# Kernel tuning notes

Measured on AMD Instinct MI355X. Metric: run time of the kernel, lower is better.

The kernel has to match this reference:

```python
import jax, jax.numpy as jnp
from jax import lax

D_MODEL = 1024
BATCH = 8
SEQ = 4096
DEPTH = 4

GRID_W = 64
CTX_LEN = 256
HEAD_DIM = 64
A_HEADS = 6
A_W = A_HEADS * HEAD_DIM
W_LORA = 64
A_LORA = 64
G_LORA = 128
A_COLS = 3 * A_W + W_LORA + A_LORA + G_LORA
B_GROUPS = 4
B_W = B_GROUPS * HEAD_DIM
CHUNK = 128
B_COLS = 2 * B_W
C_HEADS = 6
C_KV_HEADS = 2
C_GROUP = C_HEADS // C_KV_HEADS
C_W = C_HEADS * HEAD_DIM
C_KV_W = C_KV_HEADS * HEAD_DIM
C_COLS = C_W + 2 * C_KV_W
Q_BLOCK = 128
ROPE_THETA = 10000.0
ROPE_PAIRS = HEAD_DIM // 4
MIX_W = A_W + B_W + C_W
IN_COLS = A_COLS + B_COLS + C_COLS
D_FF = -(-8 * D_MODEL // (3 * 256)) * 256
NORM_EPS = 1e-6
GN_EPS = 64e-5


def rmsnorm(x, g):
    xf = x.astype(jnp.float32)
    y = xf * lax.rsqrt(jnp.mean(xf * xf, axis=-1, keepdims=True) + NORM_EPS)
    return (y * g.astype(jnp.float32)).astype(x.dtype)


def modulate(h, shift, scale):
    return h * (1 + scale) + shift


def swiglu(h, w1, w2):
    gate, up = jnp.split(h @ w1, 2, axis=-1)
    return (jax.nn.silu(gate) * up) @ w2


def short_conv3(z, w):
    zp = jnp.pad(z, ((0, 0), (1, 1), (0, 0)))
    return zp[:, :-2] * w[0] + zp[:, 1:-1] * w[1] + zp[:, 2:] * w[2]


def rope1d(x, ang):
    half = x.shape[-1] // 2
    cos = jnp.cos(ang).astype(x.dtype)
    sin = jnp.sin(ang).astype(x.dtype)
    x1, x2 = x[..., :half], x[..., half:]
    return jnp.concatenate([x1 * cos - x2 * sin, x2 * cos + x1 * sin], axis=-1)


def rope2d(x, ang_row, ang_col):
    half = HEAD_DIM // 2
    return jnp.concatenate([rope1d(x[..., :half], ang_row[None, :, None, :]),
                            rope1d(x[..., half:], ang_col[None, :, None, :])], axis=-1)


def heads(t):
    return t.reshape(t.shape[:-1] + (t.shape[-1] // HEAD_DIM, HEAD_DIM))


def rwkv_prepare(zA, conv, w0, w_up, a0, a_up, g_up, k_k, k_a):
    zA = short_conv3(zA, conv)
    r, k, v, wd, ad, gd = jnp.split(
        zA, [A_W, 2 * A_W, 3 * A_W, 3 * A_W + W_LORA, 3 * A_W + W_LORA + A_LORA], axis=-1)
    w_pre = (w0[:, None, None, :] + jnp.einsum('btr,drc->dbtc', jnp.tanh(wd), w_up)).astype(jnp.float32)
    decay = jnp.exp(-jnp.exp(-jax.nn.softplus(-w_pre) - 0.5))
    a = jax.nn.sigmoid(a0[:, None, None, :] + jnp.einsum('btr,drc->dbtc', ad, a_up))
    g = jax.nn.sigmoid(gd) @ g_up
    kk = heads(k * k_k).astype(jnp.float32)
    kk = kk / jnp.maximum(jnp.sqrt(jnp.sum(kk * kk, axis=-1, keepdims=True)), 1e-12)
    k_dir = k[None] * (1 + (a - 1) * k_a)
    return heads(r), heads(decay), heads(k_dir), heads(v), kk, heads(a), g


def _two_dirs(fwd, bwd):
    return jnp.moveaxis(jnp.stack([fwd, jnp.flip(bwd, axis=1)]).astype(jnp.float32), 2, 0)


def rwkv_scan(r, decay, k_dir, v, kk, a, state0):
    def step(S, inp):
        r_t, w_t, k_t, v_t, kk_t, a_t = inp
        sa = jnp.einsum('dbhij,dbhj->dbhi', S, -kk_t)
        S = S * w_t[..., None, :] + sa[..., :, None] * (kk_t * a_t)[..., None, :] + v_t[..., :, None] * k_t[..., None, :]
        return S, jnp.einsum('dbhij,dbhj->dbhi', S, r_t)
    xs = (_two_dirs(r, r), _two_dirs(decay[0], decay[1]), _two_dirs(k_dir[0], k_dir[1]),
          _two_dirs(v, v), _two_dirs(kk, kk), _two_dirs(a[0], a[1]))
    S, y = lax.scan(step, state0, xs)
    y = jnp.moveaxis(y, 0, 2)
    return y[0] + jnp.flip(y[1], axis=1), S


def rwkv_output(y_sum, r, k_dir, v, g, r_k, ln_g, ln_b, dtype):
    mu = jnp.mean(y_sum, axis=-1, keepdims=True)
    var = jnp.mean(jnp.square(y_sum - mu), axis=-1, keepdims=True)
    yn = ((y_sum - mu) * lax.rsqrt(var + GN_EPS)).reshape(y_sum.shape[:2] + (A_W,))
    yn = yn * ln_g.astype(jnp.float32) + ln_b.astype(jnp.float32)
    bonus = jnp.sum((r[None] * k_dir * r_k).astype(jnp.float32), axis=(0, -1))[..., None] * v.astype(jnp.float32)
    out = (yn + bonus.reshape(yn.shape)) * g.astype(jnp.float32)
    return out.astype(dtype)


def spatial_gate(zB, norm_g, sg_w, sg_b):
    zB = jax.nn.gelu(zB)
    u, v = jnp.split(zB, 2, axis=-1)
    n_b, t = v.shape[:2]
    v = rmsnorm(v.reshape(n_b, t, B_GROUPS, HEAD_DIM), norm_g.reshape(B_GROUPS, HEAD_DIM))
    v = v.reshape(n_b, t // CHUNK, CHUNK, B_GROUPS, HEAD_DIM)
    mixed = jnp.einsum('gpq,bnqgc->bnpgc', sg_w, v) + sg_b.T[:, :, None]
    return u * mixed.reshape(n_b, t, B_W)


def _split_qkv(zC):
    q, k, v = jnp.split(zC, [C_W, C_W + C_KV_W], axis=-1)
    return heads(q), heads(k), heads(v)


def _attend(q, keys, vals):
    s = jnp.einsum('bqhgd,bkhd->bhgqk', q, keys).astype(jnp.float32) * (HEAD_DIM ** -0.5)
    p = jax.nn.softmax(s, axis=-1).astype(vals.dtype)
    return jnp.einsum('bhgqk,bkhd->bqhgd', p, vals)


def gqa_attention(zC, zCc, q_g, k_g, ang_row, ang_col, need_ctx_out):
    q, k, v = _split_qkv(zC)
    qc, kc, vc = _split_qkv(zCc)
    q = rope2d(rmsnorm(q, q_g), ang_row, ang_col)
    k = rope2d(rmsnorm(k, k_g), ang_row, ang_col)
    kc = rmsnorm(kc, k_g)
    k_all = jnp.concatenate([k, kc], axis=1)
    v_all = jnp.concatenate([v, vc], axis=1)
    n_b, t = q.shape[:2]
    qb = q.reshape(n_b, t // Q_BLOCK, Q_BLOCK, C_KV_HEADS, C_GROUP, HEAD_DIM).swapaxes(0, 1)
    o = lax.map(lambda qblk: _attend(qblk, k_all, v_all), qb)
    o = o.swapaxes(0, 1).reshape(n_b, t, C_W)
    oc = None
    if need_ctx_out:
        qc = rmsnorm(qc, q_g).reshape(qc.shape[:2] + (C_KV_HEADS, C_GROUP, HEAD_DIM))
        oc = _attend(qc, kc, vc).reshape(qc.shape[:2] + (C_W,))
    return o, oc


def hybrid_layer(x, xc, c_act, cc_act, ang_row, ang_col, need_ctx_out,
                 n1, n2, ada_w, ada_b, w_in, conv, w0, w_up, a0, a_up, g_up, k_k, k_a, r_k,
                 ln_g, ln_b, sg_norm, sg_w, sg_b, q_g, k_g, w_out, w1, w2):
    sh1, sc1, g1, sh2, sc2, g2 = jnp.split((c_act @ ada_w + ada_b)[:, None, :], 6, axis=-1)
    shc1, scc1, gc1, shc2, scc2, gc2 = jnp.split(cc_act @ ada_w + ada_b, 6, axis=-1)
    z = modulate(rmsnorm(x, n1), sh1, sc1) @ w_in
    zc = modulate(rmsnorm(xc, n1), shc1, scc1) @ w_in
    zA, zB, zC = jnp.split(z, [A_COLS, A_COLS + B_COLS], axis=-1)
    zAc, zBc, zCc = jnp.split(zc, [A_COLS, A_COLS + B_COLS], axis=-1)

    pa = (conv, w0, w_up, a0, a_up, g_up, k_k, k_a)
    rc, dc, kdc, vcc, kkc, ac, gcA = rwkv_prepare(zAc, *pa)
    state0 = jnp.zeros((2, x.shape[0], A_HEADS, HEAD_DIM, HEAD_DIM), jnp.float32)
    yc, state_ctx = rwkv_scan(rc, dc, kdc, vcc, kkc, ac, state0)
    r, d, kd, v, kk, a, gA = rwkv_prepare(zA, *pa)
    y, _ = rwkv_scan(r, d, kd, v, kk, a, state_ctx)
    oA = rwkv_output(y, r, kd, v, gA, r_k, ln_g, ln_b, x.dtype)
    oB = spatial_gate(zB, sg_norm, sg_w, sg_b)
    oC, oCc = gqa_attention(zC, zCc, q_g, k_g, ang_row, ang_col, need_ctx_out)

    x = x + g1 * (jnp.concatenate([oA, oB, oC], axis=-1) @ w_out)
    x = x + g2 * swiglu(modulate(rmsnorm(x, n2), sh2, sc2), w1, w2)
    if need_ctx_out:
        oAc = rwkv_output(yc, rc, kdc, vcc, gcA, r_k, ln_g, ln_b, xc.dtype)
        oBc = spatial_gate(zBc, sg_norm, sg_w, sg_b)
        xc = xc + gc1 * (jnp.concatenate([oAc, oBc, oCc], axis=-1) @ w_out)
        xc = xc + gc2 * swiglu(modulate(rmsnorm(xc, n2), shc2, scc2), w1, w2)
    return x, xc


def setup_inputs(seed: int = 0) -> dict:
    key = jax.random.key(seed)
    ks = jax.random.split(key, 32)
    f32 = jnp.float32

    def nrm(k, shape, scale):
        return jax.random.normal(k, shape, f32) * scale

    conv_base = jnp.array([0.25, 0.8, 0.25], f32)[None, :, None]
    return {
        "x": nrm(ks[0], (BATCH, SEQ, D_MODEL), 1.0),
        "c": nrm(ks[1], (BATCH, D_MODEL), 1.0),
        "ctx": nrm(ks[2], (BATCH, CTX_LEN, D_MODEL), 1.0),
        "c_ctx": nrm(ks[3], (D_MODEL,), 1.0),
        "norm1_g": 1.0 + nrm(ks[4], (DEPTH, D_MODEL), 0.05),
        "norm2_g": 1.0 + nrm(ks[5], (DEPTH, D_MODEL), 0.05),
        "ada_w": nrm(ks[6], (DEPTH, D_MODEL, 6 * D_MODEL), 0.5 * D_MODEL ** -0.5),
        "ada_b": nrm(ks[7], (DEPTH, 6 * D_MODEL), 0.02),
        "w_in": nrm(ks[8], (DEPTH, D_MODEL, IN_COLS), D_MODEL ** -0.5),
        "rwkv_conv": conv_base + nrm(ks[9], (DEPTH, 3, A_COLS), 0.05),
        "rwkv_w0": jax.random.uniform(ks[10], (DEPTH, 2, A_W), f32, -5.0, 0.5),
        "rwkv_w_up": nrm(ks[11], (DEPTH, 2, W_LORA, A_W), 0.5 * W_LORA ** -0.5),
        "rwkv_a0": nrm(ks[12], (DEPTH, 2, A_W), 0.5),
        "rwkv_a_up": nrm(ks[13], (DEPTH, 2, A_LORA, A_W), 0.5 * A_LORA ** -0.5),
        "rwkv_g_up": nrm(ks[14], (DEPTH, G_LORA, A_W), G_LORA ** -0.5),
        "rwkv_k_k": 0.85 + nrm(ks[15], (DEPTH, A_W), 0.05),
        "rwkv_k_a": 1.0 + nrm(ks[16], (DEPTH, A_W), 0.05),
        "rwkv_r_k": nrm(ks[17], (DEPTH, A_HEADS, HEAD_DIM), 0.1),
        "rwkv_ln_g": 1.0 + nrm(ks[18], (DEPTH, A_W), 0.05),
        "rwkv_ln_b": nrm(ks[19], (DEPTH, A_W), 0.02),
        "sg_norm_g": 1.0 + nrm(ks[20], (DEPTH, B_W), 0.05),
        "sg_w": nrm(ks[21], (DEPTH, B_GROUPS, CHUNK, CHUNK), CHUNK ** -0.5),
        "sg_b": 1.0 + nrm(ks[22], (DEPTH, B_GROUPS, CHUNK), 0.05),
        "q_norm_g": 1.0 + nrm(ks[23], (DEPTH, HEAD_DIM), 0.05),
        "k_norm_g": 1.0 + nrm(ks[24], (DEPTH, HEAD_DIM), 0.05),
        "w_out": nrm(ks[25], (DEPTH, MIX_W, D_MODEL), MIX_W ** -0.5),
        "ffn_w1": nrm(ks[26], (DEPTH, D_MODEL, 2 * D_FF), D_MODEL ** -0.5),
        "ffn_w2": nrm(ks[27], (DEPTH, D_FF, D_MODEL), D_FF ** -0.5),
        "final_norm_g": 1.0 + nrm(ks[28], (D_MODEL,), 0.05),
    }


def reference(x, c, ctx, c_ctx, norm1_g, norm2_g, ada_w, ada_b, w_in, rwkv_conv, rwkv_w0, rwkv_w_up,
              rwkv_a0, rwkv_a_up, rwkv_g_up, rwkv_k_k, rwkv_k_a, rwkv_r_k, rwkv_ln_g, rwkv_ln_b,
              sg_norm_g, sg_w, sg_b, q_norm_g, k_norm_g, w_out, ffn_w1, ffn_w2, final_norm_g):
    n_tok = x.shape[1]
    ROWS = n_tok // GRID_W
    row = jnp.repeat(jnp.arange(ROWS, dtype=jnp.float32), GRID_W)
    col = jnp.tile(jnp.arange(GRID_W, dtype=jnp.float32), ROWS)
    inv_freq = ROPE_THETA ** (-jnp.arange(ROPE_PAIRS, dtype=jnp.float32) / ROPE_PAIRS)
    ang_row = row[:, None] * inv_freq[None, :]
    ang_col = col[:, None] * inv_freq[None, :]
    c_act = jax.nn.silu(c)
    cc_act = jax.nn.silu(c_ctx)
# ... rest of the reference not shown
```

## Files before the change

kernel.hip:

```cpp
#include <hip/hip_runtime.h>
#include <hip/hip_bf16.h>
#include <hip/hip_cooperative_groups.h>
#include <cstdio>
namespace cg = cooperative_groups;

typedef __attribute__((ext_vector_type(8))) short bf16x8;
typedef __attribute__((ext_vector_type(4))) float f32x4;
typedef unsigned short u16;
typedef __attribute__((ext_vector_type(2))) float float2v;

#define DEV __device__ __forceinline__
DEV int tid_l() { int t = threadIdx.x; asm volatile("" : "+v"(t)); return t; }
DEV int bid_l() { int b = blockIdx.x; asm volatile("" : "+s"(b)); return b; }

constexpr int DM = 1024, NBATCH = 8, SEQ = 4096, DEPTH = 4, CTXL = 256;
constexpr int MC = NBATCH * CTXL;
constexpr int ML = NBATCH * SEQ;
constexpr int MT = MC + ML;
constexpr int INC = 2560, DFF = 2816;
constexpr int NMT = MT / 128;
#ifndef PROBE_MASK
#define PROBE_MASK 0
#endif
#define SCAN_REP 1
#define ATT_REP 1
#define SG_REP 1

struct P {
  const float *x, *c, *ctx, *c_ctx, *n1g, *n2g, *ada_w, *ada_b, *w_in, *conv, *w0, *w_up, *a0, *a_up, *g_up,
      *k_k, *k_a, *r_k, *ln_g, *ln_b, *sgn, *sg_w, *sg_b, *q_g, *k_g, *w_out, *w1, *w2, *fng;
  float* out;
  u16 *wIn, *wOut, *w1t, *w2t, *wUpT, *aUpT, *gUpT, *sgW;
  float *mods, *rope;
  int* cnt;
  float* xc;
  u16 *act, *z, *h, *vTl, *vTc;
  float *y, *bonus, *invn;
};

typedef __attribute__((ext_vector_type(2))) __bf16 bf16x2v;
typedef __attribute__((ext_vector_type(2))) float f32x2v;
DEV unsigned pk2(float a, float b) {
  f32x2v v = {a, b};
  bf16x2v r = __builtin_convertvector(v, bf16x2v);
  return *(unsigned*)&r;
}
DEV u16 f2bf(float f) { return (u16)(pk2(f, 0.f) & 0xffffu); }
DEV float bf2f(u16 h) { return __uint_as_float(((unsigned)h) << 16); }
DEV float sigmoidf_(float x) { return __builtin_amdgcn_rcpf(1.f + __expf(-x)); }
DEV float siluf_(float x) { return x * __builtin_amdgcn_rcpf(1.f + __expf(-x)); }
DEV float geluf_(float x) {
  float u = 0.7978845608028654f * (x + 0.044715f * x * x * x);
  return 0.5f * x * (1.f + tanhf(u));
}
DEV int swz(int r, int ch) { return r * 128 + ((ch ^ ((r >> 1) & 7)) << 4); }

template <int CTRL>
DEV float dppf(float v) {
  return __int_as_float(__builtin_amdgcn_update_dpp(0, __float_as_int(v), CTRL, 0xF, 0xF, false));
}
DEV float red16_sum(float v) {
  v += dppf<0xB1>(v);
  v += dppf<0x4E>(v);
  v += dppf<0x141>(v);
  v += dppf<0x140>(v);
  return v;
}
DEV float red16_max(float v) {
  v = fmaxf(v, dppf<0xB1>(v));
  v = fmaxf(v, dppf<0x4E>(v));
  v = fmaxf(v, dppf<0x141>(v));
  v = fmaxf(v, dppf<0x140>(v));
  return v;
}
DEV float wave_sum(float v) {
#pragma unroll
  for (int o = 32; o >= 1; o >>= 1) v += __shfl_xor(v, o);
  return v;
}
DEV f32x4 mfma16(bf16x8 a, bf16x8 b, f32x4 c) { return __builtin_amdgcn_mfma_f32_16x16x32_bf16(a, b, c, 0, 0, 0); }

DEV void tr_tile(const float* __restrict__ src, u16* __restrict__ dst, int K, int N, int kt, int nt, bool il, float* lds) {
  const int tid = tid_l();
  const int k0 = kt * 64, n0 = nt * 64;
  {
    const int c = tid & 63, r0 = tid >> 6;
#pragma unroll 4
    for (int i = 0; i < 16; ++i) {
      int r = r0 + i * 4;
      lds[r * 65 + c] = src[(size_t)(k0 + r) * N + n0 + c];
// ... 115 lines not shown
#pragma unroll
        for (int i = 0; i < 4; ++i) v[u][i] = *(const float4*)(src + i * 256 + lane * 4);
      }
    }
#pragma unroll
    for (int u = 0; u < 4; ++u) {
      const int r = r0 + u * nw;
      if (r < MT) {
        const int s = r < MC ? 8 : (r - MC) >> 12;
        const float* md = p.mods + ((size_t)l * 9 + s) * 6144;
        float ss = 0.f;
#pragma unroll
        for (int i = 0; i < 4; ++i) ss += v[u][i].x * v[u][i].x + v[u][i].y * v[u][i].y + v[u][i].z * v[u][i].z + v[u][i].w * v[u][i].w;
        ss = wave_sum(ss);
        const float rstd = rsqrtf(ss * (1.f / DM) + 1e-6f);
#pragma unroll
        for (int i = 0; i < 4; ++i) {
          const int c = i * 256 + lane * 4;
          float4 gg = *(const float4*)(g + c);
          float4 sh = *(const float4*)(md + shoff + c);
          float4 sc = *(const float4*)(md + scoff + c);
          float o0 = v[u][i].x * rstd * gg.x * (1.f + sc.x) + sh.x;
          float o1 = v[u][i].y * rstd * gg.y * (1.f + sc.y) + sh.y;
          float o2 = v[u][i].z * rstd * gg.z * (1.f + sc.z) + sh.z;
          float o3 = v[u][i].w * rstd * gg.w * (1.f + sc.w) + sh.w;
          uint2 o;
          o.x = pk2(o0, o1);
          o.y = pk2(o2, o3);
          *(uint2*)(p.act + (size_t)r * DM + c) = o;
        }
      }
    }
  }
}

DEV void final_norm(const P& p) {
  const int tid = tid_l();
  const int lane = tid & 63;
  const int gw = bid_l() * 4 + (tid >> 6), nw = gridDim.x * 4;
  for (int r0 = gw; r0 < ML; r0 += 4 * nw) {
    float4 v[4][4];
#pragma unroll
    for (int u = 0; u < 4; ++u) {
      const int r = r0 + u * nw;
      if (r < ML) {
#pragma unroll
        for (int i = 0; i < 4; ++i) v[u][i] = *(const float4*)(p.out + (size_t)r * DM + i * 256 + lane * 4);
      }
    }
#pragma unroll
    for (int u = 0; u < 4; ++u) {
      const int r = r0 + u * nw;
      if (r < ML) {
        float ss = 0.f;
#pragma unroll
        for (int i = 0; i < 4; ++i) ss += v[u][i].x * v[u][i].x + v[u][i].y * v[u][i].y + v[u][i].z * v[u][i].z + v[u][i].w * v[u][i].w;
        ss = wave_sum(ss);
        const float rstd = rsqrtf(ss * (1.f / DM) + 1e-6f);
#pragma unroll
        for (int i = 0; i < 4; ++i) {
          const int c = i * 256 + lane * 4;
          float4 gg = *(const float4*)(p.fng + c);
          float4 o;
          o.x = v[u][i].x * rstd * gg.x;
          o.y = v[u][i].y * rstd * gg.y;
          o.z = v[u][i].z * rstd * gg.z;
          o.w = v[u][i].w * rstd * gg.w;
          *(float4*)(p.out + (size_t)r * DM + c) = o;
        }
      }
    }
  }
}

enum { EPI_Z = 0, EPI_RES = 1, EPI_SWIGLU = 2 };

template <int EPI>
DEV void gemm_phase(const P& p, int l, const u16* __restrict__ A, int lda, const u16* __restrict__ Bt, int K, int NT,
                           int mt_lo, int goff, char* smem, int dry = 0) {
  const int tid = tid_l(), lane = tid & 63, wid = tid >> 6, wr = wid >> 1, wc = wid & 1, l15 = lane & 15, quad = lane >> 4;
  const int nmt = NMT - mt_lo;
  const int nk = K / 64;
  const int npn = NT >> 2;
  const int npatch = (nmt >> 4) * npn;
  const int tmax = ((npatch + 7) >> 3) * 512;
#define G_MAP(T, OK, M0, N0)                                                                        \
  {                                                                                                 \
    const int xcd_ = (T)&7, sidx_ = (T) >> 3;                                                       \
    const int gp_ = (sidx_ >> 6) * 8 + xcd_;                                                        \
    OK = (T) < tmax && gp_ < npatch;                                                                \
    const int within_ = sidx_ & 63;                                                                 \
    M0 = (mt_lo + (gp_ / npn) * 16 + (within_ & 15)) * 128;                                         \
    N0 = ((gp_ % npn) * 4 + (within_ >> 4)) * 128;                                                  \
  }
  uint4 xa0, xa1, xa2, xa3, xb0, xb1, xb2, xb3, ya0, ya1, ya2, ya3, yb0, yb1, yb2, yb3;
  int t = bid_l();
  bool have;
  int m0, n0;
  G_MAP(t, have, m0, n0);
  const u16* Ag = A + (size_t)(m0 + (tid >> 3)) * lda + (tid & 7) * 8;
  const u16* Bg = Bt + (size_t)(n0 + (tid >> 3)) * K + (tid & 7) * 8;
  bool primed = false;
  while (have) {
    f32x4 acc[4][4];
#pragma unroll
    for (int i = 0; i < 4; ++i)
#pragma unroll
      for (int j = 0; j < 4; ++j) acc[i][j] = f32x4{0.f, 0.f, 0.f, 0.f};
#define G_GL(P, KT)                                                          \
    {                                                                        \
      const int k0_ = (KT)*64;                                               \
      P##a0 = *(const uint4*)(Ag + k0_);                                     \
      P##b0 = *(const uint4*)(Bg + k0_);                                     \
      P##a1 = *(const uint4*)(Ag + (size_t)32 * lda + k0_);                  \
      P##b1 = *(const uint4*)(Bg + (size_t)32 * K + k0_);                    \
      P##a2 = *(const uint4*)(Ag + (size_t)64 * lda + k0_);                  \
      P##b2 = *(const uint4*)(Bg + (size_t)64 * K + k0_);                    \
      P##a3 = *(const uint4*)(Ag + (size_t)96 * lda + k0_);                  \
      P##b3 = *(const uint4*)(Bg + (size_t)96 * K + k0_);                    \
    }
#define G_LS(P, BUF)                                                         \
    {                                                                        \
      char* Aw_ = smem + (BUF)*32768;                                        \
      *(uint4*)(Aw_ + swz((tid >> 3), tid & 7)) = P##a0;                     \
      *(uint4*)(Aw_ + 16384 + swz((tid >> 3), tid & 7)) = P##b0;             \
      *(uint4*)(Aw_ + swz((tid >> 3) + 32, tid & 7)) = P##a1;                \
      *(uint4*)(Aw_ + 16384 + swz((tid >> 3) + 32, tid & 7)) = P##b1;        \
      *(uint4*)(Aw_ + swz((tid >> 3) + 64, tid & 7)) = P##a2;                \
      *(uint4*)(Aw_ + 16384 + swz((tid >> 3) + 64, tid & 7)) = P##b2;        \
      *(uint4*)(Aw_ + swz((tid >> 3) + 96, tid & 7)) = P##a3;                \
      *(uint4*)(Aw_ + 16384 + swz((tid >> 3) + 96, tid & 7)) = P##b3;        \
    }
#define G_COMPUTE(BUF)                                                                                             \
    {                                                                                                              \
      const char* As = smem + (BUF)*32768;                                                                         \
      const char* Bs = As + 16384;                                                                                 \
      _Pragma("unroll") for (int kh = 0; kh < 2; ++kh) {                                                           \
        bf16x8 a[4], b[4];                                                                                         \
        _Pragma("unroll") for (int mi = 0; mi < 4; ++mi)                                                           \
            a[mi] = *(const bf16x8*)(As + swz(wr * 64 + mi * 16 + l15, kh * 4 + quad));                            \
        _Pragma("unroll") for (int ni = 0; ni < 4; ++ni)                                                           \
            b[ni] = *(const bf16x8*)(Bs + swz(wc * 64 + ni * 16 + l15, kh * 4 + quad));                            \
        _Pragma("unroll") for (int mi = 0; mi < 4; ++mi)                                                           \
            _Pragma("unroll") for (int ni = 0; ni < 4; ++ni) acc[mi][ni] = mfma16(b[ni], a[mi], acc[mi][ni]);      \
      }                                                                                                            \
    }
    if (!primed) {
      G_GL(x, 0);
      G_GL(y, 1);
    }
    G_LS(x, 0);
    if (2 < nk) G_GL(x, 2);
    __syncthreads();
    for (int kt = 0; kt < nk; kt += 2) {
      G_COMPUTE(0);
      G_LS(y, 1);
      if (kt + 3 < nk) G_GL(y, kt + 3);
      __syncthreads();
      G_COMPUTE(1);
      if (kt + 2 < nk) G_LS(x, 0);
      if (kt + 4 < nk) G_GL(x, kt + 4);
      __syncthreads();
    }
    const int em0 = m0, en0 = n0;
    t += gridDim.x;
    G_MAP(t, have, m0, n0);
    if (have) {
      Ag = A + (size_t)(m0 + (tid >> 3)) * lda + (tid & 7) * 8;
      Bg = Bt + (size_t)(n0 + (tid >> 3)) * K + (tid & 7) * 8;
      G_GL(x, 0);
      G_GL(y, 1);
      primed = true;
    }
    if (dry) {
      if (acc[0][0][0] == 1.2345e33f) p.bonus[0] = acc[1][1][1] + acc[2][2][2] + acc[3][3][3];
      continue;
    }
    const int cw0 = en0 + wc * 64;
    if constexpr (EPI == EPI_Z) {
      if (cw0 < 1920) {
#pragma unroll
        for (int mi = 0; mi < 4; ++mi) {
          const int r = em0 + wr * 64 + mi * 16 + l15;
#pragma unroll
          for (int ni = 0; ni < 4; ++ni)
            *(uint2*)(p.z + (size_t)r * INC + cw0 + ni * 16 + quad * 4) =
                make_uint2(pk2(acc[mi][ni][0], acc[mi][ni][1]), pk2(acc[mi][ni][2], acc[mi][ni][3]));
          __builtin_amdgcn_sched_barrier(0);
        }
      } else {
        const int hh = (cw0 - 1920) >> 6;
        if (hh < 8) {
          const float* gp = (hh < 6 ? p.q_g : p.k_g) + l * 64;
          float4 gv[4];
#pragma unroll
          for (int ni = 0; ni < 4; ++ni) gv[ni] = *(const float4*)(gp + ni * 16 + quad * 4);
          const float qs = hh < 6 ? 0.125f : 1.f;
#pragma unroll
          for (int mi = 0; mi < 4; ++mi) {
            const int r = em0 + wr * 64 + mi * 16 + l15;
            float ss = 0.f;
#pragma unroll
            for (int ni = 0; ni < 4; ++ni)
#pragma unroll
              for (int j = 0; j < 4; ++j) ss += acc[mi][ni][j] * acc[mi][ni][j];
            ss += __shfl_xor(ss, 16);
            ss += __shfl_xor(ss, 32);
            const float rstd = rsqrtf(ss * (1.f / 64.f) + 1e-6f) ;
            float yv[4][4];
#pragma unroll
            for (int ni = 0; ni < 4; ++ni) {
              yv[ni][0] = acc[mi][ni][0] * rstd * gv[ni].x;
              yv[ni][1] = acc[mi][ni][1] * rstd * gv[ni].y;
              yv[ni][2] = acc[mi][ni][2] * rstd * gv[ni].z;
              yv[ni][3] = acc[mi][ni][3] * rstd * gv[ni].w;
            }
            if (r >= MC) {
              const int tt = (r - MC) & 4095;
              const int prow = tt >> 6, pcol = tt & 63;
              const float* rr_ = p.rope + (prow * 16 + quad * 4) * 2;
              const float* rc_ = p.rope + (pcol * 16 + quad * 4) * 2;
              const float4 ra = *(const float4*)rr_, rb = *(const float4*)(rr_ + 4);
              const float4 ca = *(const float4*)rc_, cb = *(const float4*)(rc_ + 4);
              const float cr[4] = {ra.x, ra.z, rb.x, rb.z}, sr[4] = {ra.y, ra.w, rb.y, rb.w};
              const float cc[4] = {ca.x, ca.z, cb.x, cb.z}, sc[4] = {ca.y, ca.w, cb.y, cb.w};
#pragma unroll
              for (int j = 0; j < 4; ++j) {
                const float a0 = yv[0][j] * cr[j] - yv[1][j] * sr[j], a1 = yv[1][j] * cr[j] + yv[0][j] * sr[j];
                const float a2 = yv[2][j] * cc[j] - yv[3][j] * sc[j], a3 = yv[3][j] * cc[j] + yv[2][j] * sc[j];
                yv[0][j] = a0; yv[1][j] = a1; yv[2][j] = a2; yv[3][j] = a3;
              }
            }
#pragma unroll
            for (int ni = 0; ni < 4; ++ni)
              *(uint2*)(p.z + (size_t)r * INC + cw0 + ni * 16 + quad * 4) =
                  make_uint2(pk2(yv[ni][0] * qs, yv[ni][1] * qs), pk2(yv[ni][2] * qs, yv[ni][3] * qs));
            __builtin_amdgcn_sched_barrier(0);
          }
        } else {
          const int kvh = hh - 8;
#pragma unroll
          for (int mi = 0; mi < 4; ++mi) {
            const int r = em0 + wr * 64 + mi * 16 + l15;
            u16* vb;
            int vstride;
            if (r < MC) { vb = p.vTc + ((size_t)(((r >> 8) * 2 + kvh) * 64)) * CTXL + (r & 255); vstride = CTXL; }
            else { const int rr = r - MC; vb = p.vTl + ((size_t)(((rr >> 12) * 2 + kvh) * 64)) * SEQ + (rr & 4095); vstride = SEQ; }
#pragma unroll
            for (int ni = 0; ni < 4; ++ni)
#pragma unroll
              for (int j = 0; j < 4; ++j) vb[(size_t)(ni * 16 + quad * 4 + j) * vstride] = f2bf(acc[mi][ni][j]);
            __builtin_amdgcn_sched_barrier(0);
          }
        }
      }
    } else if constexpr (EPI == EPI_RES) {
      const int s = em0 < MC ? 8 : (em0 - MC) >> 12;
      const float* gate = p.mods + ((size_t)l * 9 + s) * 6144 + goff;
      float4 gv[4];
#pragma unroll
      for (int ni = 0; ni < 4; ++ni) gv[ni] = *(const float4*)(gate + cw0 + ni * 16 + quad * 4);
#pragma unroll
      for (int mi = 0; mi < 4; ++mi) {
        const int r = em0 + wr * 64 + mi * 16 + l15;
        const float* src;
        if (l == 0 && goff == 2048) src = r < MC ? p.ctx + (size_t)r * DM : p.x + (size_t)(r - MC) * DM;
        else src = r < MC ? p.xc + (size_t)r * DM : p.out + (size_t)(r - MC) * DM;
        float* dst = r < MC ? p.xc + (size_t)r * DM : p.out + (size_t)(r - MC) * DM;
#pragma unroll
        for (int ni = 0; ni < 4; ++ni) {
          const int c = cw0 + ni * 16 + quad * 4;
          const float4 xv = *(const float4*)(src + c);
          float4 o;
          o.x = xv.x + gv[ni].x * acc[mi][ni][0];
          o.y = xv.y + gv[ni].y * acc[mi][ni][1];
          o.z = xv.z + gv[ni].z * acc[mi][ni][2];
          o.w = xv.w + gv[ni].w * acc[mi][ni][3];
          *(float4*)(dst + c) = o;
        }
        __builtin_amdgcn_sched_barrier(0);
      }
    } else {
      const int hc0 = (en0 >> 1) + wc * 32;
#pragma unroll
      for (int mi = 0; mi < 4; ++mi) {
        const int r = em0 + wr * 64 + mi * 16 + l15;
#pragma unroll
        for (int pp = 0; pp < 2; ++pp) {
          float hv[4];
#pragma unroll
          for (int j = 0; j < 4; ++j) hv[j] = siluf_(acc[mi][2 * pp][j]) * acc[mi][2 * pp + 1][j];
          *(uint2*)(p.h + (size_t)r * DFF + hc0 + pp * 16 + quad * 4) = make_uint2(pk2(hv[0], hv[1]), pk2(hv[2], hv[3]));
        }
        __builtin_amdgcn_sched_barrier(0);
      }
    }
  }
}
#undef G_GL
#undef G_LS
#undef G_COMPUTE
#undef G_MAP

template <int LPR>
DEV float red_lpr(float v) {
  v += dppf<0xB1>(v);
  v += dppf<0x4E>(v);
  if (LPR >= 8) v += dppf<0x141>(v);
  if (LPR >= 16) v += dppf<0x140>(v);
  return v;
}

constexpr int SCAN_LPR = 8;
constexpr int SCAN_RPB = 256 / SCAN_LPR;
constexpr int SCAN_NPART = 64 / SCAN_RPB;
constexpr int SCAN_JL = 64 / SCAN_LPR;
constexpr int SCAN_ITEMS = 96 * SCAN_NPART;

DEV float red8_sum(float v) {
  v += dppf<0xB1>(v);
  v += dppf<0x4E>(v);
  v += dppf<0x141>(v);
  return v;
}
DEV float tanh_fast(float x) {
  float e = __expf(2.f * x);
  return 1.f - 2.f * __builtin_amdgcn_rcpf(1.f + e);
}

struct ChunkPos { int len, rowbase, tlo; };
DEV ChunkPos chunk_pos(int c, int d, int b) {
  ChunkPos cp;
// ... 424 lines not shown
#pragma unroll
  for (int mi = 0; mi < 2; ++mi)
#pragma unroll
    for (int j = 0; j < 4; ++j) {
      const int pr = wid * 32 + mi * 16 + quad * 4 + j;
      const float bias = p.sg_b[(size_t)(l * 4 + g) * 128 + pr];
#pragma unroll
      for (int ni = 0; ni < 4; ++ni) {
        const int c = ni * 16 + l15;
        float u = geluf_(bf2f(p.z[(size_t)(m0 + pr) * INC + 1408 + g * 64 + c]));
        p.act[(size_t)(m0 + pr) * DM + 384 + g * 64 + c] = f2bf(u * (acc[mi][ni][j] + bias));
      }
    }
  __syncthreads();
}

DEV void mix_phase(const P& p, int l, char* smem, int cidx) {
  __shared__ int s_item;
  const bool last = (l == DEPTH - 1);
  const int n_attn = last ? 1536 : 1632;
  const int ck_lo = last ? 16 : 0;
  const int n_sg = (NMT - ck_lo) * 4;
  const int total = SCAN_ITEMS + n_attn + n_sg;
  const int bid = bid_l();
  bool first = bid < SCAN_ITEMS;
  for (;;) {
    int it;
    if (first) {
      it = bid;
      first = false;
    } else {
      if (tid_l() == 0) s_item = SCAN_ITEMS + atomicAdd(p.cnt + cidx, 1);
      __syncthreads();
      it = s_item;
      __syncthreads();
    }
    if (it >= total) break;
    if (it < SCAN_ITEMS) {
      int nr = SCAN_REP; asm volatile("" : "+s"(nr));
      for (int rr = 0; rr < nr; ++rr) scan_item(p, l, it, smem);
    } else if (it < SCAN_ITEMS + n_attn) {
      int nr = ATT_REP; asm volatile("" : "+s"(nr));
      for (int rr = 0; rr < nr; ++rr) { attn_item(p, it - SCAN_ITEMS, smem); __syncthreads(); }
    } else {
      int i2 = it - SCAN_ITEMS - n_attn;
      int nr = SG_REP; asm volatile("" : "+s"(nr));
      for (int rr = 0; rr < nr; ++rr) sgate_item(p, l, ck_lo + (i2 >> 2), i2 & 3, smem);
    }
  }
}

DEV void apost_phase(const P& p, int l, int mt_lo, char* smem) {
  const int tid = tid_l(), lane = tid & 63, wid = tid >> 6, l15 = lane & 15, quad = lane >> 4;
  const int nit = (NMT - mt_lo) * 6;
  for (int it = bid_l(); it < nit; it += gridDim.x) {
    const int mt = mt_lo + it / 6;
    const int hh = it % 6;
    const int m0 = mt * 128;
    bf16x8 a[2][4];
#pragma unroll
    for (int mi = 0; mi < 2; ++mi)
#pragma unroll
      for (int ks = 0; ks < 4; ++ks)
        a[mi][ks] = *(const bf16x8*)(p.z + (size_t)(m0 + wid * 32 + mi * 16 + l15) * INC + 1280 + ks * 32 + quad * 8);
    {
      f32x4 acc[2][4];
#pragma unroll
      for (int mi = 0; mi < 2; ++mi)
#pragma unroll
        for (int ni = 0; ni < 4; ++ni) acc[mi][ni] = f32x4{0.f, 0.f, 0.f, 0.f};
#pragma unroll
      for (int ks = 0; ks < 4; ++ks) {
        bf16x8 bb[4];
#pragma unroll
        for (int ni = 0; ni < 4; ++ni)
          bb[ni] = *(const bf16x8*)(p.gUpT + ((size_t)l * 384 + hh * 64 + ni * 16 + l15) * 128 + ks * 32 + quad * 8);
#pragma unroll
        for (int mi = 0; mi < 2; ++mi)
#pragma unroll
          for (int ni = 0; ni < 4; ++ni) acc[mi][ni] = mfma16(a[mi][ks], bb[ni], acc[mi][ni]);
      }
      float lg[4], lb[4];
#pragma unroll
      for (int ni = 0; ni < 4; ++ni) {
        const int c = hh * 64 + ni * 16 + l15;
        lg[ni] = p.ln_g[l * 384 + c];
        lb[ni] = p.ln_b[l * 384 + c];
      }
#pragma unroll
      for (int mi = 0; mi < 2; ++mi)
#pragma unroll
        for (int j = 0; j < 4; ++j) {
          const int r = m0 + wid * 32 + mi * 16 + quad * 4 + j;
          float ys[4], vv[4];
          float sm = 0.f;
#pragma unroll
          for (int ni = 0; ni < 4; ++ni) {
            const int c = hh * 64 + ni * 16 + l15;
            ys[ni] = p.y[(size_t)r * 384 + c] + p.y[((size_t)MT + r) * 384 + c];
            vv[ni] = bf2f(p.z[(size_t)r * INC + 768 + c]);
            sm += ys[ni];
          }
          const float4 bq0 = *(const float4*)(p.bonus + (size_t)r * 48 + hh * 4);
          const float4 bq1 = *(const float4*)(p.bonus + (size_t)r * 48 + (6 + hh) * 4);
          const float bon = (bq0.x + bq0.y) + (bq0.z + bq0.w) + (bq1.x + bq1.y) + (bq1.z + bq1.w);
          sm = red16_sum(sm);
// ... 48 lines not shown
#pragma unroll
    for (int e = 0; e < 4; ++e) {
      c0[e] = cw[col + e]; c1[e] = cw[1408 + col + e]; c2[e] = cw[2816 + col + e];
      kk4[e] = isk ? p.k_k[l * 384 + (col - 384) + e] : 0.f;
    }
    const int hh = isk ? (col - 384) >> 6 : 0;
    u16* zc = p.z + col;
    uint2 prev = pass ? hp1 : hp0;
    const uint2 halo_n = pass ? hn1 : hn0;
    uint2 cur = ld8(zc + (size_t)ra * INC);
    for (int r = ra; r < rb; r += NR) {
      uint2 w[NR + 2];
      w[0] = prev;
      w[1] = cur;
#pragma unroll
      for (int q = 0; q < NR; ++q) {
        const int rr = r + 1 + q;
        w[q + 2] = rr < rb ? ld8(zc + (size_t)rr * INC) : halo_n;
      }
#pragma unroll
      for (int q = 0; q < NR; ++q) {
        const int rr = r + q;
        const uint2 xp = w[q], xc = w[q + 1], xn = w[q + 2];
        const int tt = rr < MC ? (rr & 255) : ((rr - MC) & 4095);
        const int len = rr < MC ? 256 : 4096;
        const float mp = tt > 0 ? 1.f : 0.f, mn = tt < len - 1 ? 1.f : 0.f;
        float fp[4], fc[4], fn[4], o[4];
        up4(xp, fp); up4(xc, fc); up4(xn, fn);
#pragma unroll
        for (int e = 0; e < 4; ++e) {
          float v = fc[e] * c1[e] + mp * (fp[e] * c0[e]) + mn * (fn[e] * c2[e]);
          if (typ == 1) v = tanh_fast(v);
          else if (typ == 2) v = sigmoidf_(v);
          o[e] = v;
        }
        if (isk) {
          float q0 = o[0] * kk4[0], q1 = o[1] * kk4[1], q2 = o[2] * kk4[2], q3 = o[3] * kk4[3];
          float ss = red16_sum(q0 * q0 + q1 * q1 + q2 * q2 + q3 * q3);
          if (l15 == 0 && rr < rb) p.invn[(size_t)rr * 8 + hh] = 1.f / fmaxf(sqrtf(ss), 1e-12f);
        }
        if (rr < rb) *(uint2*)(zc + (size_t)rr * INC) = make_uint2(pk2(o[0], o[1]), pk2(o[2], o[3]));
      }
      prev = w[NR];
      cur = w[NR + 1];
    }
  }
}

__global__ void __launch_bounds__(256, 2) fwd_megakernel(P p, int ph_lo, int ph_hi) {
  __shared__ __attribute__((aligned(16))) char smem[65536 - 64];
  cg::grid_group grid = cg::this_grid();
  for (int ph = ph_lo; ph < ph_hi; ++ph) {
    if (ph > ph_lo) grid.sync();
    if (ph == 0) {
      phase0(p, smem);
      if (PROBE_MASK & 256) { grid.sync(); phase0(p, smem); }
      if (PROBE_MASK & 1024) { for (int i = 0; i < 50; ++i) grid.sync(); }
      continue;
    }
    if (ph == 1 + 8 * DEPTH) { final_norm(p); continue; }
    const int l = (ph - 1) >> 3, sub = (ph - 1) & 7;
    const bool last = (l == DEPTH - 1);
    const int mt_lo = last ? 16 : 0;
    int nrep = ((PROBE_MASK >> sub) & 1) ? 2 : 1;
    asm volatile("" : "+s"(nrep));
    for (int rep = 0; rep < nrep; ++rep) {
      if (rep) grid.sync();
      const int dry = (rep + 1 < nrep && !(PROBE_MASK & 512)) ? 1 : 0;
      if (sub == 0 || sub == 5) {
        const bool n2 = sub == 5;
        norm_phase(p, l, (n2 ? p.n2g : p.n1g) + l * DM, n2 ? 3072 : 0, n2 ? 4096 : 1024, n2 ? mt_lo * 128 : 0, !n2 && l == 0);
      } else if (sub == 1) {
        gemm_phase<EPI_Z>(p, l, p.act, DM, p.wIn + (size_t)l * 2560 * 1024, 1024, 20, 0, 0, smem, dry);
      } else if (sub == 2) {
        if (rep == 0) { prep_phase(p, l, grid); grid.sync(); }
        mix_phase(p, l, smem, l + 8 * rep);
      } else if (sub == 3) {
        apost_phase(p, l, mt_lo, smem);
      } else if (sub == 4 || sub == 7) {
        const bool g4 = sub == 7;
        gemm_phase<EPI_RES>(p, l, g4 ? p.h : p.act, g4 ? DFF : DM,
                            g4 ? p.w2t + (size_t)l * 1024 * 2816 : p.wOut + (size_t)l * 1024 * 1024, g4 ? 2816 : 1024, 8, mt_lo,
                            g4 ? 5120 : 2048, smem, dry);
      } else {
        gemm_phase<EPI_SWIGLU>(p, l, p.act, DM, p.w1t + (size_t)l * 5632 * 1024, 1024, 44, mt_lo, 0, smem, dry);
      }
    }
  }
}

extern "C" void kernel_launch(void* const* d_in, const int* in_sizes, int n_in, void* d_out, int out_size, void* d_ws,
                              size_t ws_size, hipStream_t stream) {
  static int grid_blocks = 0;
  if (!grid_blocks) {
    int dev = 0, cus = 0, per_cu = 0;
    hipGetDevice(&dev);
    hipDeviceGetAttribute(&cus, hipDeviceAttributeMultiprocessorCount, dev);
    hipOccupancyMaxActiveBlocksPerMultiprocessor(&per_cu, fwd_megakernel, 256, 0);
    if (per_cu > 2) per_cu = 2;
    if (per_cu < 1) per_cu = 1;
    grid_blocks = cus * per_cu;
  }
  P p{};
  const float* const* in = (const float* const*)d_in;
  p.x = in[0]; p.c = in[1]; p.ctx = in[2]; p.c_ctx = in[3]; p.n1g = in[4]; p.n2g = in[5]; p.ada_w = in[6]; p.ada_b = in[7];
  p.w_in = in[8]; p.conv = in[9]; p.w0 = in[10]; p.w_up = in[11]; p.a0 = in[12]; p.a_up = in[13]; p.g_up = in[14];
  p.k_k = in[15]; p.k_a = in[16]; p.r_k = in[17]; p.ln_g = in[18]; p.ln_b = in[19]; p.sgn = in[20]; p.sg_w = in[21];
  p.sg_b = in[22]; p.q_g = in[23]; p.k_g = in[24]; p.w_out = in[25]; p.w1 = in[26]; p.w2 = in[27]; p.fng = in[28];
  p.out = (float*)d_out;
  char* ws = (char*)d_ws;
  size_t off = 0;
  auto take = [&](size_t bytes) { char* r = ws + off; off += (bytes + 255) & ~(size_t)255; return r; };
  p.wIn = (u16*)take((size_t)4 * 2560 * 1024 * 2);
  p.wOut = (u16*)take((size_t)4 * 1024 * 1024 * 2);
  p.w1t = (u16*)take((size_t)4 * 5632 * 1024 * 2);
  p.w2t = (u16*)take((size_t)4 * 1024 * 2816 * 2);
  p.wUpT = (u16*)take((size_t)8 * 384 * 64 * 2);
  p.aUpT = (u16*)take((size_t)8 * 384 * 64 * 2);
  p.gUpT = (u16*)take((size_t)4 * 384 * 128 * 2);
  p.sgW = (u16*)take((size_t)16 * 128 * 128 * 2);
  p.mods = (float*)take((size_t)4 * 9 * 6144 * 4);
  p.rope = (float*)take(2048 * 4);
  p.cnt = (int*)take(256);
  p.xc = (float*)take((size_t)MC * DM * 4);
  p.act = (u16*)take((size_t)MT * DM * 2);
  p.z = (u16*)take((size_t)MT * DFF * 2);
  p.h = p.z;
  p.vTl = (u16*)take((size_t)16 * 64 * SEQ * 2);
  p.vTc = (u16*)take((size_t)16 * 64 * CTXL * 2);
  p.y = (float*)take((size_t)2 * MT * 384 * 4);
  p.bonus = (float*)take((size_t)MT * 48 * 4);
  p.invn = (float*)take((size_t)MT * 8 * 4);
  if (off > ws_size) { fprintf(stderr, "workspace too small: need %zu have %zu\n", off, ws_size); return; }
  int ph_lo = 0, ph_hi = 2 + 8 * DEPTH;
  void* args[] = {&p, &ph_lo, &ph_hi};
  hipError_t e = hipLaunchCooperativeKernel((void*)fwd_megakernel, dim3(grid_blocks), dim3(256), args, 0, stream);
  if (e != hipSuccess) fprintf(stderr, "cooperative launch failed: %s (grid %d)\n", hipGetErrorString(e), grid_blocks);
}
```

Before: 11.98 ms.

## Fold adaLN RMSNorm into residual GEMM epilogues and drop separate norm phases

The two per-layer norm phases are removed. Each residual GEMM epilogue now writes the next stage's gamma*(1+scale)-scaled bf16 activations and atomically accumulates per-row sums of squares. The following GEMM applies the rsqrt row scale plus a precomputed shift@W bias in its epilogue; that bias is computed once in a new setup phase, which also replaces final_norm's reduction. This removes two grid-wide syncs and two full activation read/write passes per layer. In exchange it adds float atomics, a per-layer matvec precompute, and reordered rounding: the activation is quantised before normalisation and the shift moves into the bias.

```diff
diff --git a/kernel.hip b/kernel.hip
--- a/kernel.hip
+++ b/kernel.hip
@@ -36,6 +36,8 @@
   float* xc;
   u16 *act, *z, *h, *vTl, *vTc;
   float *y, *bonus, *invn;
+  float *rss1, *rss2, *bz, *bh;
+  u16* act2;
 };
 
 typedef __attribute__((ext_vector_type(2))) __bf16 bf16x2v;
@@ -257,11 +259,7 @@
     for (int u = 0; u < 4; ++u) {
       const int r = r0 + u * nw;
       if (r < ML) {
-        float ss = 0.f;
-#pragma unroll
-        for (int i = 0; i < 4; ++i) ss += v[u][i].x * v[u][i].x + v[u][i].y * v[u][i].y + v[u][i].z * v[u][i].z + v[u][i].w * v[u][i].w;
-        ss = wave_sum(ss);
-        const float rstd = rsqrtf(ss * (1.f / DM) + 1e-6f);
+        const float rstd = rsqrtf(p.rss1[MC + r] * (1.f / DM) + 1e-6f);
 #pragma unroll
         for (int i = 0; i < 4; ++i) {
           const int c = i * 256 + lane * 4;
@@ -278,11 +276,93 @@
   }
 }
 
+DEV void phase0b(const P& p, char* smem) {
+  float* lds = (float*)smem;
+  const int tid = tid_l(), lane = tid & 63;
+  for (int it = bid_l(); it < 512; it += gridDim.x) {
+    const bool isz = it < 160;
+    const int i2 = isz ? it : it - 160;
+    const int l = isz ? i2 / 40 : i2 / 88, cb = isz ? i2 % 40 : i2 % 88;
+    const int N = isz ? 2560 : 5632;
+    const float* W = isz ? p.w_in + (size_t)l * 1024 * 2560 : p.w1 + (size_t)l * 1024 * 5632;
+    for (int e = tid; e < 9 * 1024; e += 256) {
+      const int s9 = e >> 10, k = e & 1023;
+      lds[e] = p.mods[((size_t)l * 9 + s9) * 6144 + (isz ? 0 : 3072) + k];
+    }
+    __syncthreads();
+    const int col = tid & 63, kq = tid >> 6;
+    const int n = cb * 64 + col;
+    float acc[9];
+#pragma unroll
+    for (int s9 = 0; s9 < 9; ++s9) acc[s9] = 0.f;
+    const float* wp = W + n;
+#pragma unroll 4
+    for (int k = kq * 256; k < kq * 256 + 256; ++k) {
+      const float w = wp[(size_t)k * N];
+#pragma unroll
+      for (int s9 = 0; s9 < 9; ++s9) acc[s9] += lds[s9 * 1024 + k] * w;
+    }
+    __syncthreads();
+    float* red = lds + 9216;
+#pragma unroll
+    for (int s9 = 0; s9 < 9; ++s9) red[(kq * 9 + s9) * 64 + col] = acc[s9];
+    __syncthreads();
+    for (int e = tid; e < 9 * 64; e += 256) {
+      const int s9 = e >> 6, cc = e & 63;
+      const float v = red[(0 * 9 + s9) * 64 + cc] + red[(1 * 9 + s9) * 64 + cc] + red[(2 * 9 + s9) * 64 + cc] + red[(3 * 9 + s9) * 64 + cc];
+      const int gn = cb * 64 + cc;
+      if (isz) p.bz[((size_t)l * 9 + s9) * 2560 + gn] = v;
+      else {
+        const int j = gn < DFF ? gn : gn - DFF;
+        const int np = (j >> 4) * 32 + (j & 15) + (gn < DFF ? 0 : 16);
+        p.bh[((size_t)l * 9 + s9) * 5632 + np] = v;
+      }
+    }
+    __syncthreads();
+  }
+  const int gw = bid_l() * 4 + (tid >> 6), nw = gridDim.x * 4;
+  for (int r0 = gw; r0 < MT; r0 += 4 * nw) {
+    float4 v[4][4];
+#pragma unroll
+    for (int u = 0; u < 4; ++u) {
+      const int r = r0 + u * nw;
+      if (r < MT) {
+        const float* src = r < MC ? p.ctx + (size_t)r * DM : p.x + (size_t)(r - MC) * DM;
+#pragma unroll
+        for (int i = 0; i < 4; ++i) v[u][i] = *(const float4*)(src + i * 256 + lane * 4);
+      }
+    }
+#pragma unroll
+    for (int u = 0; u < 4; ++u) {
+      const int r = r0 + u * nw;
+      if (r < MT) {
+        const int s9 = r < MC ? 8 : (r - MC) >> 12;
+        const float* md = p.mods + (size_t)s9 * 6144 + 1024;
+        float ss = 0.f;
+#pragma unroll
+        for (int i = 0; i < 4; ++i) ss += v[u][i].x * v[u][i].x + v[u][i].y * v[u][i].y + v[u][i].z * v[u][i].z + v[u][i].w * v[u][i].w;
+        ss = wave_sum(ss);
+        if (lane == 0) p.rss1[r] = ss;
+#pragma unroll
+        for (int i = 0; i < 4; ++i) {
+          const int c = i * 256 + lane * 4;
+          const float4 gg = *(const float4*)(p.n1g + c);
+          const float4 sc = *(const float4*)(md + c);
+          *(uint2*)(p.act + (size_t)r * DM + c) =
+              make_uint2(pk2(v[u][i].x * gg.x * (1.f + sc.x), v[u][i].y * gg.y * (1.f + sc.y)),
+                         pk2(v[u][i].z * gg.z * (1.f + sc.z), v[u][i].w * gg.w * (1.f + sc.w)));
+        }
+      }
+    }
+  }
+}
+
 enum { EPI_Z = 0, EPI_RES = 1, EPI_SWIGLU = 2 };
+struct GX { float* rss_acc; u16* aout; const float* gnext; int lmod; int scoff; };
 
 template <int EPI>
 DEV void gemm_phase(const P& p, int l, const u16* __restrict__ A, int lda, const u16* __restrict__ Bt, int K, int NT,
-                           int mt_lo, int goff, char* smem, int dry = 0) {
+                           int mt_lo, int goff, char* smem, GX gx, int dry = 0) {
   const int tid = tid_l(), lane = tid & 63, wid = tid >> 6, wr = wid >> 1, wc = wid & 1, l15 = lane & 15, quad = lane >> 4;
   const int nmt = NMT - mt_lo;
   const int nk = K / 64;
@@ -382,6 +462,25 @@
       continue;
     }
     const int cw0 = en0 + wc * 64;
+    if constexpr (EPI == EPI_Z || EPI == EPI_SWIGLU) {
+      const int sb_ = em0 < MC ? 8 : (em0 - MC) >> 12;
+      const float* rssp = EPI == EPI_Z ? p.rss1 : p.rss2;
+      const float* bias = EPI == EPI_Z ? p.bz + ((size_t)l * 9 + sb_) * 2560 + cw0 : p.bh + ((size_t)l * 9 + sb_) * 5632 + cw0;
+      float rsv[4];
+#pragma unroll
+      for (int mi = 0; mi < 4; ++mi) rsv[mi] = rsqrtf(rssp[em0 + wr * 64 + mi * 16 + l15] * (1.f / DM) + 1e-6f);
+#pragma unroll
+      for (int ni = 0; ni < 4; ++ni) {
+        const float4 bb = *(const float4*)(bias + ni * 16 + quad * 4);
+#pragma unroll
+        for (int mi = 0; mi < 4; ++mi) {
+          acc[mi][ni][0] = acc[mi][ni][0] * rsv[mi] + bb.x;
+          acc[mi][ni][1] = acc[mi][ni][1] * rsv[mi] + bb.y;
+          acc[mi][ni][2] = acc[mi][ni][2] * rsv[mi] + bb.z;
+          acc[mi][ni][3] = acc[mi][ni][3] * rsv[mi] + bb.w;
+        }
+      }
+    }
     if constexpr (EPI == EPI_Z) {
       if (cw0 < 1920) {
 #pragma unroll
@@ -462,9 +561,17 @@
     } else if constexpr (EPI == EPI_RES) {
       const int s = em0 < MC ? 8 : (em0 - MC) >> 12;
       const float* gate = p.mods + ((size_t)l * 9 + s) * 6144 + goff;
-      float4 gv[4];
-#pragma unroll
-      for (int ni = 0; ni < 4; ++ni) gv[ni] = *(const float4*)(gate + cw0 + ni * 16 + quad * 4);
+      float4 gv[4], gm[4];
+#pragma unroll
+      for (int ni = 0; ni < 4; ++ni) {
+        gv[ni] = *(const float4*)(gate + cw0 + ni * 16 + quad * 4);
+        gm[ni] = make_float4(0.f, 0.f, 0.f, 0.f);
+        if (gx.aout) {
+          const float4 g4 = *(const float4*)(gx.gnext + cw0 + ni * 16 + quad * 4);
+          const float4 s4 = *(const float4*)(p.mods + ((size_t)gx.lmod * 9 + s) * 6144 + gx.scoff + cw0 + ni * 16 + quad * 4);
+          gm[ni] = make_float4(g4.x * (1.f + s4.x), g4.y * (1.f + s4.y), g4.z * (1.f + s4.z), g4.w * (1.f + s4.w));
+        }
+      }
 #pragma unroll
       for (int mi = 0; mi < 4; ++mi) {
         const int r = em0 + wr * 64 + mi * 16 + l15;
@@ -472,6 +579,7 @@
         if (l == 0 && goff == 2048) src = r < MC ? p.ctx + (size_t)r * DM : p.x + (size_t)(r - MC) * DM;
         else src = r < MC ? p.xc + (size_t)r * DM : p.out + (size_t)(r - MC) * DM;
         float* dst = r < MC ? p.xc + (size_t)r * DM : p.out + (size_t)(r - MC) * DM;
+        float ssq = 0.f;
 #pragma unroll
         for (int ni = 0; ni < 4; ++ni) {
           const int c = cw0 + ni * 16 + quad * 4;
@@ -482,7 +590,15 @@
           o.z = xv.z + gv[ni].z * acc[mi][ni][2];
           o.w = xv.w + gv[ni].w * acc[mi][ni][3];
           *(float4*)(dst + c) = o;
-        }
+          ssq += o.x * o.x + o.y * o.y + o.z * o.z + o.w * o.w;
+          if (gx.aout) {
+            *(uint2*)(gx.aout + (size_t)r * DM + c) =
+                make_uint2(pk2(o.x * gm[ni].x, o.y * gm[ni].y), pk2(o.z * gm[ni].z, o.w * gm[ni].w));
+          }
+        }
+        ssq += __shfl_xor(ssq, 16);
+        ssq += __shfl_xor(ssq, 32);
+        if (quad == 0) unsafeAtomicAdd(gx.rss_acc + r, ssq);
         __builtin_amdgcn_sched_barrier(0);
       }
     } else {
@@ -1013,6 +1129,7 @@
 
 DEV void apost_phase(const P& p, int l, int mt_lo, char* smem) {
   const int tid = tid_l(), lane = tid & 63, wid = tid >> 6, l15 = lane & 15, quad = lane >> 4;
+  for (int i = bid_l() * 256 + tid; i < MT; i += gridDim.x * 256) { p.rss1[i] = 0.f; p.rss2[i] = 0.f; }
   const int nit = (NMT - mt_lo) * 6;
   for (int it = bid_l(); it < nit; it += gridDim.x) {
     const int mt = mt_lo + it / 6;
@@ -1167,39 +1284,35 @@
   cg::grid_group grid = cg::this_grid();
   for (int ph = ph_lo; ph < ph_hi; ++ph) {
     if (ph > ph_lo) grid.sync();
-    if (ph == 0) {
-      phase0(p, smem);
-      if (PROBE_MASK & 256) { grid.sync(); phase0(p, smem); }
-      if (PROBE_MASK & 1024) { for (int i = 0; i < 50; ++i) grid.sync(); }
-      continue;
-    }
-    if (ph == 1 + 8 * DEPTH) { final_norm(p); continue; }
-    const int l = (ph - 1) >> 3, sub = (ph - 1) & 7;
+    if (ph == 0) { phase0(p, smem); continue; }
+    if (ph == 1) { phase0b(p, smem); continue; }
+    if (ph == 2 + 6 * DEPTH) { final_norm(p); continue; }
+    const int l = (ph - 2) / 6, sub = (ph - 2) % 6;
     const bool last = (l == DEPTH - 1);
     const int mt_lo = last ? 16 : 0;
-    int nrep = ((PROBE_MASK >> sub) & 1) ? 2 : 1;
-    asm volatile("" : "+s"(nrep));
-    for (int rep = 0; rep < nrep; ++rep) {
-      if (rep) grid.sync();
-      const int dry = (rep + 1 < nrep && !(PROBE_MASK & 512)) ? 1 : 0;
-      if (sub == 0 || sub == 5) {
-        const bool n2 = sub == 5;
-        norm_phase(p, l, (n2 ? p.n2g : p.n1g) + l * DM, n2 ? 3072 : 0, n2 ? 4096 : 1024, n2 ? mt_lo * 128 : 0, !n2 && l == 0);
-      } else if (sub == 1) {
-        gemm_phase<EPI_Z>(p, l, p.act, DM, p.wIn + (size_t)l * 2560 * 1024, 1024, 20, 0, 0, smem, dry);
-      } else if (sub == 2) {
-        if (rep == 0) { prep_phase(p, l, grid); grid.sync(); }
-        mix_phase(p, l, smem, l + 8 * rep);
-      } else if (sub == 3) {
-        apost_phase(p, l, mt_lo, smem);
-      } else if (sub == 4 || sub == 7) {
-        const bool g4 = sub == 7;
-        gemm_phase<EPI_RES>(p, l, g4 ? p.h : p.act, g4 ? DFF : DM,
-                            g4 ? p.w2t + (size_t)l * 1024 * 2816 : p.wOut + (size_t)l * 1024 * 1024, g4 ? 2816 : 1024, 8, mt_lo,
-                            g4 ? 5120 : 2048, smem, dry);
-      } else {
-        gemm_phase<EPI_SWIGLU>(p, l, p.act, DM, p.w1t + (size_t)l * 5632 * 1024, 1024, 44, mt_lo, 0, smem, dry);
-      }
+    GX g0{};
+    g0.rss_acc = nullptr; g0.aout = nullptr; g0.gnext = nullptr; g0.lmod = 0; g0.scoff = 0;
+    if (sub == 0) {
+      gemm_phase<EPI_Z>(p, l, p.act, DM, p.wIn + (size_t)l * 2560 * 1024, 1024, 20, 0, 0, smem, g0, 0);
+    } else if (sub == 1) {
+      prep_phase(p, l, grid);
+      grid.sync();
+      mix_phase(p, l, smem, l);
+    } else if (sub == 2) {
+      apost_phase(p, l, mt_lo, smem);
+    } else if (sub == 3 || sub == 5) {
+      const bool g4 = sub == 5;
+      GX gx{};
+      gx.rss_acc = g4 ? p.rss1 : p.rss2;
+      gx.aout = g4 ? (last ? nullptr : p.act) : p.act2;
+      gx.gnext = g4 ? p.n1g + (last ? 0 : (l + 1) * DM) : p.n2g + l * DM;
+      gx.lmod = g4 ? (last ? l : l + 1) : l;
+      gx.scoff = g4 ? 1024 : 4096;
+      gemm_phase<EPI_RES>(p, l, g4 ? p.h : p.act, g4 ? DFF : DM,
+                          g4 ? p.w2t + (size_t)l * 1024 * 2816 : p.wOut + (size_t)l * 1024 * 1024, g4 ? 2816 : 1024, 8, mt_lo,
+                          g4 ? 5120 : 2048, smem, gx, 0);
+    } else {
+      gemm_phase<EPI_SWIGLU>(p, l, p.act2, DM, p.w1t + (size_t)l * 5632 * 1024, 1024, 44, mt_lo, 0, smem, g0, 0);
     }
   }
 }
@@ -1246,8 +1359,13 @@
   p.y = (float*)take((size_t)2 * MT * 384 * 4);
   p.bonus = (float*)take((size_t)MT * 48 * 4);
   p.invn = (float*)take((size_t)MT * 8 * 4);
+  p.rss1 = (float*)take((size_t)MT * 4);
+  p.rss2 = (float*)take((size_t)MT * 4);
+  p.bz = (float*)take((size_t)4 * 9 * 2560 * 4);
+  p.bh = (float*)take((size_t)4 * 9 * 5632 * 4);
+  p.act2 = (u16*)p.y;
   if (off > ws_size) { fprintf(stderr, "workspace too small: need %zu have %zu\n", off, ws_size); return; }
-  int ph_lo = 0, ph_hi = 2 + 8 * DEPTH;
+  int ph_lo = 0, ph_hi = 3 + 6 * DEPTH;
   void* args[] = {&p, &ph_lo, &ph_hi};
   hipError_t e = hipLaunchCooperativeKernel((void*)fwd_megakernel, dim3(grid_blocks), dim3(256), args, 0, stream);
   if (e != hipSuccess) fprintf(stderr, "cooperative launch failed: %s (grid %d)\n", hipGetErrorString(e), grid_blocks);
```

Measured after the change: 11.93 ms. Within noise of the previous version (-0.4%).
